# Kernel optimization log

Hardware: AMD Instinct MI355X
Metric: run time of the kernel (lower is better)

Reference implementation:

```python
"""Hybrid conditioned decoder trunk: 4 interleaved layers (FoX forgetting attention / chunked causal gMLP),
each followed by a causal depthwise-conv gated FFN; adaLN conditioning on every sub-layer; final RMSNorm.

Inputs:  x (BATCH, SEQ, D_MODEL) float32, c (BATCH, D_MODEL) float32, plus parameters.
Output:  (BATCH, SEQ, D_MODEL)
"""
import jax, jax.numpy as jnp
from jax import lax

D_MODEL = 2048
BATCH = 8
SEQ = 4096
DEPTH = 4

N_MIXERS = 2
N_A = (DEPTH + 1) // 2
N_B = DEPTH // 2
HEAD_DIM = 128
N_HEADS = D_MODEL // HEAD_DIM
Q_BLOCK = 128
CHUNK = 128
D_GM = D_MODEL
GM_GROUP = 128
N_GM_GROUPS = D_GM // GM_GROUP
D_FF = 5504
CONV_W = 3
EPS = 1e-6


def rms_norm(x, g):
    xf = x.astype(jnp.float32)
    y = xf * lax.rsqrt(jnp.mean(xf * xf, axis=-1, keepdims=True) + EPS)
    return (y * g.astype(jnp.float32)).astype(x.dtype)


def modulate(h, shift, scale):
    return h * (1 + scale[:, None, :]) + shift[:, None, :]


def fox_attention(h, w_in, b_f, w_o):
    """Forgetting attention: softmax(q k^T / sqrt(d) + F_t - F_s) v, F = cumsum(log sigmoid(forget logits))."""
    B, S, D = h.shape
    proj = h @ w_in
    q = proj[..., :D].reshape(B, S, N_HEADS, HEAD_DIM).transpose(0, 2, 1, 3)
    k = proj[..., D:2 * D].reshape(B, S, N_HEADS, HEAD_DIM).transpose(0, 2, 1, 3)
    v = proj[..., 2 * D:3 * D].reshape(B, S, N_HEADS, HEAD_DIM).transpose(0, 2, 1, 3)
    f_logit = (proj[..., 3 * D:] + b_f).astype(jnp.float32)
    log_f = jax.nn.log_sigmoid(f_logit)
    F = jnp.cumsum(log_f, axis=1).transpose(0, 2, 1)
    scale = HEAD_DIM ** -0.5
    outs = []
    for i in range(S // Q_BLOCK):
        lo, hi = i * Q_BLOCK, (i + 1) * Q_BLOCK
        qb = q[:, :, lo:hi]
        kb = k[:, :, :hi]
        vb = v[:, :, :hi]
        s = jnp.einsum('bhqd,bhkd->bhqk', qb, kb).astype(jnp.float32) * scale
        s = s + F[:, :, lo:hi, None] - F[:, :, None, :hi]
        q_pos = lo + jnp.arange(Q_BLOCK)
        k_pos = jnp.arange(hi)
        mask = k_pos[None, :] <= q_pos[:, None]
        s = jnp.where(mask, s, -jnp.inf)
        p = jax.nn.softmax(s, axis=-1).astype(v.dtype)
        outs.append(jnp.einsum('bhqk,bhkd->bhqd', p, vb))
    o = jnp.concatenate(outs, axis=2)
    o = o.transpose(0, 2, 1, 3).reshape(B, S, D)
    return o @ w_o


def chunked_gmlp(h, w_in, v_g, w_s, b_s, w_o):
    """gMLP spatial gating within 128-position chunks: u * (W_s v + b), W_s causal lower-triangular per group."""
    B, S, _ = h.shape
    z = jax.nn.gelu(h @ w_in)
    u, v = z[..., :D_GM], z[..., D_GM:]
    v = rms_norm(v, v_g)
    vc = v.reshape(B, S // CHUNK, CHUNK, N_GM_GROUPS, GM_GROUP)
    causal = jnp.tril(jnp.ones((CHUNK, CHUNK), dtype=w_s.dtype))
    w = w_s * causal[None]
    sv = jnp.einsum('gts,bnsgd->bntgd', w, vc)
    sv = sv + b_s.T[None, None, :, :, None]
    gated = u * sv.reshape(B, S, D_GM)
    return gated @ w_o


def conv_ffn(h, w_in, conv_w, conv_b, w_out):
    """Gated MLP with causal depthwise conv (width 3) between up-projection and activation."""
    a = h @ w_in
    S = a.shape[1]
    ap = jnp.pad(a, ((0, 0), (CONV_W - 1, 0), (0, 0)))
    a = (conv_w[0] * ap[:, 0:S] + conv_w[1] * ap[:, 1:S + 1]
         + conv_w[2] * ap[:, 2:S + 2] + conv_b)
    gate, up = a[..., :D_FF], a[..., D_FF:]
    return (jax.nn.silu(gate) * up) @ w_out


def setup_inputs(seed: int = 0) -> dict:
    key = jax.random.key(seed)
    ks = jax.random.split(key, 24)
    f32 = jnp.float32
    nrm = lambda k, shape, s: jax.random.normal(k, shape, f32) * s
    D = D_MODEL
    return {
        "x": nrm(ks[0], (BATCH, SEQ, D), 1.0),
        "c": nrm(ks[1], (BATCH, D), 1.0),
        "mod_w": nrm(ks[2], (DEPTH, D, 6 * D), 0.5 * D ** -0.5),
        "mod_b": nrm(ks[3], (DEPTH, 6 * D), 0.02),
        "mix_norm_g": 1.0 + nrm(ks[4], (DEPTH, D), 0.02),
        "ffn_norm_g": 1.0 + nrm(ks[5], (DEPTH, D), 0.02),
        "attn_w_in": nrm(ks[6], (N_A, D, 3 * D + N_HEADS), D ** -0.5),
        "attn_b_f": jax.random.uniform(ks[7], (N_A, N_HEADS), f32, 1.0, 6.0),
        "attn_w_o": nrm(ks[8], (N_A, D, D), D ** -0.5),
        "gm_w_in": nrm(ks[9], (N_B, D, 2 * D_GM), D ** -0.5),
        "gm_v_g": 1.0 + nrm(ks[10], (N_B, D_GM), 0.02),
        "gm_w_s": nrm(ks[11], (N_B, N_GM_GROUPS, CHUNK, CHUNK), CHUNK ** -0.5),
        "gm_b_s": 1.0 + nrm(ks[12], (N_B, N_GM_GROUPS, CHUNK), 0.1),
        "gm_w_o": nrm(ks[13], (N_B, D_GM, D), D_GM ** -0.5),
        "ffn_w_in": nrm(ks[14], (DEPTH, D, 2 * D_FF), D ** -0.5),
        "ffn_conv_w": nrm(ks[15], (DEPTH, CONV_W, 2 * D_FF), CONV_W ** -0.5),
        "ffn_conv_b": nrm(ks[16], (DEPTH, 2 * D_FF), 0.02),
        "ffn_w_out": nrm(ks[17], (DEPTH, D_FF, D), D_FF ** -0.5),
        "final_g": 1.0 + nrm(ks[18], (D,), 0.02),
    }


def reference(x, c, mod_w, mod_b, mix_norm_g, ffn_norm_g, attn_w_in, attn_b_f, attn_w_o,
              gm_w_in, gm_v_g, gm_w_s, gm_b_s, gm_w_o, ffn_w_in, ffn_conv_w, ffn_conv_b,
              ffn_w_out, final_g):
    c_act = jax.nn.silu(c)
    for i in range(DEPTH):
        mod = c_act @ mod_w[i] + mod_b[i]
        sh1, sc1, g1, sh2, sc2, g2 = jnp.split(mod, 6, axis=-1)
        h = modulate(rms_norm(x, mix_norm_g[i]), sh1, sc1)
        j = i // N_MIXERS
        if i % N_MIXERS == 0:
            y = fox_attention(h, attn_w_in[j], attn_b_f[j], attn_w_o[j])
        else:
            y = chunked_gmlp(h, gm_w_in[j], gm_v_g[j], gm_w_s[j], gm_b_s[j], gm_w_o[j])
        x = x + g1[:, None, :] * y
        h = modulate(rms_norm(x, ffn_norm_g[i]), sh2, sc2)
        x = x + g2[:, None, :] * conv_ffn(h, ffn_w_in[i], ffn_conv_w[i], ffn_conv_b[i], ffn_w_out[i])
    return rms_norm(x, final_g)
```

## Files before the change

kernel.hip:

```cpp
#include <hip/hip_runtime.h>
#include <hip/hip_bf16.h>
#include <cstdio>
#include <cstdint>
__device__ __forceinline__ int ltid() { int t = (int)threadIdx.x; asm volatile("" : "+v"(t)); return t; }
namespace pg8 {
#define PG8_LAS __attribute__((address_space(3)))
typedef unsigned short bf16_t;
typedef short bf16x8 __attribute__((ext_vector_type(8)));
typedef float f32x4 __attribute__((ext_vector_type(4)));
typedef unsigned u32x4 __attribute__((ext_vector_type(4)));
constexpr int BM = 256, BK = 64, HALF = 128, HTB = HALF * BK * 2  , STAGE_BYTES = 8 * HTB, NXCD = 8, WGM = 8;

__host__ __device__ __forceinline__ int lds_byte(int r, int c) { const int st = (r >> 4) * 2 + (c >> 5), rr = r & 15, cc = c & 31, ob = rr * 64 + cc * 2; return st * 1024 + (ob ^ (((ob >> 9) & 1) << 5)); }
__host__ __device__ __forceinline__ void stage_rc(int b, int& R, int& C) { const int st = b / 1024, sb = b % 1024, swz = sb ^ (((sb >> 9) & 1) << 5); R = (st >> 1) * 16 + swz / 64; C = (st & 1) * 32 + (swz % 64) / 2; }
__host__ __device__ __forceinline__ int perm32(int rho) { const int n = rho >> 4, i = rho & 15; return 8 * (i >> 2) + 4 * n + (i & 3); }

struct Unit { int pm, pn; };
struct Gemm { const bf16_t* A; const bf16_t* Bt; int M, N, K; };

struct StaticOrder {
    int nM, nN, nwg, G, c;
    __host__ __device__ void init(int M, int N, int G_, int c_) { nM = M / BM; nN = N / BM; nwg = nM * nN; G = G_; c = c_; }
    __host__ __device__ bool next(int i, Unit& u) const {
        const long L = (long)i * G + c; if (L >= nwg) return false;
// ... 319 lines not shown
#define SWRITE_HV(bf) do { *(bf16x8*)(V_lds + (bf) * SHM_V + vst0) = S.st_v0; *(bf16x8*)(V_lds + (bf) * SHM_V + vst1) = S.st_v1; } while (0)
#define SWRITE_H(bf) do { SWRITE_HV(bf); SWRITE_HK(bf); } while (0)
#define SLOAD_F(p, k0) do { S.sf0 = *(const f32x4*)ROW(p, k0, sr); S.sf1 = *(const f32x4*)(ROW(p, k0, sr) + 4);                \
                            S.sf2 = *(const f32x4*)ROW(p, k0, 32 + sr); S.sf3 = *(const f32x4*)(ROW(p, k0, 32 + sr) + 4); } while (0)
#define SWRITE_KF(bf) do { *(bf16x8*)(K_lds + (bf) * SHM_K + kws) = pack8(S.sf0, S.sf1); *(bf16x8*)(K_lds + (bf) * SHM_K + kws + 32 * 256) = pack8(S.sf2, S.sf3); } while (0)
#define SWRITE_VF(bf) do { *(bf16x8*)(V_lds + (bf) * SHM_V + vst0) = pack8(S.sf0, S.sf1); *(bf16x8*)(V_lds + (bf) * SHM_V + vst1) = pack8(S.sf2, S.sf3); } while (0)
template <class TIn, class TOut>
__device__ __forceinline__ void causal_swa_prime(const BlockRef<TIn, TOut>& cur, int W, char* lds, Seam<TIn>& S) {
    constexpr bool F32 = same_t<TIn, float>::v;
    const int tid = ltid(), wid = __builtin_amdgcn_readfirstlane(tid >> 6), lane = tid & 63, r32 = lane & 31, hi = lane >> 5;
    const int sr = tid >> 4, sc = (tid & 15) * 8, kws = KSWZ(sr, sc * 2); char* K_lds = lds + 2 * SHM_V;
    const int kb0 = swa_jlo(cur.P0, W) * KVBLK;
    for (int d0 = 0; d0 < 8; ++d0) S.qr[d0] = load8<TIn>(cur.Q + (size_t)(wid * QBLK + r32) * D + d0 * 16 + hi * 8);
    if constexpr (F32) { SLOAD_F((const float*)cur.K, kb0); VMW(); SWRITE_KF(0); SBAR(); SLOAD_F((const float*)cur.V, kb0); }
    else { SLOAD_H(cur.K, cur.V, kb0); VMW(); SWRITE_HK(0); }
    __syncthreads();
}
template <class TIn, class TOut>
__device__ __forceinline__ void causal_swa_block(const BlockRef<TIn, TOut>& cur, const BlockRef<TIn, TOut>& nxt, int skv, int W, char* lds, Seam<TIn>& S) {
    constexpr bool F32 = same_t<TIn, float>::v;
    const int tid = ltid(), wid = __builtin_amdgcn_readfirstlane(tid >> 6), lane = tid & 63, r32 = lane & 31, hi = lane >> 5;
    const int j_lo = swa_jlo(cur.P0, W);
    int j_hi = (cur.P0 + QB - 1) / KVBLK + 1; if (j_hi > skv / KVBLK) j_hi = skv / KVBLK;
    const int NT = j_hi - j_lo;
    const int kbn = swa_jlo(nxt.P0, W) * KVBLK;
    const int qlo = cur.P0 + wid * QBLK, qm = qlo + r32 - 4 * hi;
    char* V_lds = lds; char* K_lds = lds + 2 * SHM_V;
    float* ws = (float*)(lds + 2 * SHM_V + 2 * SHM_K) + wid * 64; float* li_l = ws, * al_l = ws + 32;
    float m_reg = -1e30f, l_reg = 0; f32x16 o[4] = {};
    float* fbuf = (float*)(lds + LDS_FB);
    { const int nk = cur.P0 + QB;
      for (int i4 = tid * 4; i4 < nk; i4 += 64 * NW * 4) *(f32x4*)(fbuf + i4) = *(const f32x4*)(cur.FB + i4);
      __syncthreads(); }
    const char* fbl = (const char*)fbuf + hi * 16;
    const int sr = tid >> 4, sc = (tid & 15) * 8, vst0 = v_st(sr, sc), vst1 = v_st(32 + sr, sc), kws = KSWZ(sr, sc * 2);
    const int vb0 = (int)(uintptr_t)V_lds + v_rd_base(lane);
    const TIn* Kh = cur.K; const TIn* Vh = cur.V;
#define RESC(a) do { if (__any((a) < 1.f)) { if (hi == 0) al_l[r32] = (a); asm volatile("s_waitcnt lgkmcnt(0)" ::: "memory");              \
                     for (int d_ = 0; d_ < 4; ++d_) for (int r = 0; r < 16; ++r) o[d_][r] *= al_l[crow(r, hi)]; } } while (0)
#define KBASE(t) ((j_lo + (t)) * KVBLK)
#define ACT(t) (KBASE(t) <= qlo + QBLK - 1 && KBASE(t) + KVBLK - 1 >= qlo - W + 1)
#define MASKT(P0_, P1_, t) do { const int kb_ = KBASE(t); if ((!SK || ACT(t)) && (kb_ + KVBLK - 1 > qlo || kb_ <= qlo + QBLK - 1 - W)) mask_tile(P0_, P1_, qm - kb_, (unsigned)W); } while (0)
    constexpr int NQL = F32 ? 16 : 8;
    constexpr bool SK = WSKIP && !F32;
#define SEAM_K0() do { VMWN(NQL); if constexpr (F32) { SWRITE_KF(0); SBAR(); SLOAD_F((const float*)nxt.V, kbn); } else { SWRITE_HK(0); } SBAR(); } while (0)
    f32x16 pA0, pA1, pB0, pB1; float mnA, mnB, alA, alB; bf16x8 pa0, pa1, pa2, pa3;
    if constexpr (F32) { VMW(); SWRITE_VF(0); SBAR(); } else { SWRITE_HV(0); SBAR(); }
    if (NT > 1) { if constexpr (F32) SLOAD_F((const float*)Kh, KBASE(1)); else SLOAD_H(Kh, Vh, KBASE(1)); }
    SBAR(); qkt<0, SK>(pA0, pA1, K_lds, r32, hi, S.qr, ACT(0), fbl + KBASE(0) * 4);
    if constexpr (F32) { if (NT > 1) { VMW(); SWRITE_KF(1); SBAR(); SLOAD_F((const float*)Vh, KBASE(1)); } }
    MASKT(pA0, pA1, 0); partialSM(pA0, pA1, m_reg, mnA, alA);
    if (NT > 1) { VMW(); if constexpr (F32) { SWRITE_VF(1); SBAR(); if (NT > 2) SLOAD_F((const float*)Kh, KBASE(2)); } else SWRITE_H(1); }
    __syncthreads();
#define HALF_STEP(PX0, PX1, mnX, alX, PY0, PY1, alY, t, KB, VB, SB) do {                                                      \
        SBAR(); qkt<KB, SK>(PX0, PX1, K_lds, r32, hi, S.qr, ACT(t), fbl + KBASE(t) * 4);                                             \
        finishSM(PY0, PY1, alY, l_reg, pa0, pa1, pa2, pa3); SBAR();                                                           \
        if ((t) + 1 < NT) { if constexpr (F32) { VMW(); SWRITE_KF(SB); SBAR(); SLOAD_F((const float*)Vh, KBASE((t) + 1)); }  \
                            else { SLOAD_H(Kh, Vh, KBASE((t) + 1)); } SBAR(); }                                               \
        pv_tile<VB, SK>(o, vb0, pa0, pa1, pa2, pa3, ACT((t) - 1)); MASKT(PX0, PX1, (t)); partialSM(PX0, PX1, m_reg, mnX, alX);                                        \
        __syncthreads();                                                                                                      \
        if ((t) + 1 < NT) { VMW(); if constexpr (F32) { SWRITE_VF(SB); SBAR(); if ((t) + 2 < NT) SLOAD_F((const float*)Kh, KBASE((t) + 2)); } \
                            else { SWRITE_H(SB); } }                                                                          \
        RESC(alX); __syncthreads(); } while (0)
    for (int t = 1; t + 1 < NT; t += 2) {
        HALF_STEP(pB0, pB1, mnB, alB, pA0, pA1, alA, t, 1, 0, 0);
        HALF_STEP(pA0, pA1, mnA, alA, pB0, pB1, alB, t + 1, 0, 1, 1);
    }
    const bool even = (NT & 1) == 0;
    if (even) { SBAR(); qkt<1, SK>(pB0, pB1, K_lds, r32, hi, S.qr, ACT(NT - 1), fbl + KBASE(NT - 1) * 4); SBAR(); }
#define QROW(e) (nxt.Q + (size_t)(wid * QBLK + r32) * D + ((e) >> 1) * 16 + hi * 8 + ((e) & 1) * 4)
    if constexpr (F32) { SLOAD_F((const float*)nxt.K, kbn); SBAR();
#pragma unroll
        for (int e = 0; e < 8; ++e) S.tq[e] = *(const f32x4*)QROW(e); }
    else { SLOAD_H(nxt.K, nxt.V, kbn); SBAR();
#pragma unroll
        for (int d0 = 0; d0 < 8; ++d0) S.qr[d0] = load8<TIn>(nxt.Q + (size_t)(wid * QBLK + r32) * D + d0 * 16 + hi * 8); }
    SBAR();
    finishSM(pA0, pA1, alA, l_reg, pa0, pa1, pa2, pa3); SBAR();
    if constexpr (F32) {
#pragma unroll
        for (int e = 8; e < 16; ++e) S.tq[e] = *(const f32x4*)QROW(e); SBAR(); }
#undef QROW
    pv_tile<0, SK>(o, vb0, pa0, pa1, pa2, pa3, ACT(even ? NT - 2 : NT - 1));
    if (even) { MASKT(pB0, pB1, NT - 1); partialSM(pB0, pB1, m_reg, mnB, alB); __syncthreads(); RESC(alB);
        finishSM(pB0, pB1, alB, l_reg, pa0, pa1, pa2, pa3); SBAR(); pv_tile<1, SK>(o, vb0, pa0, pa1, pa2, pa3, ACT(NT - 1)); }
    SBAR(); SEAM_K0();
    if (hi == 0) li_l[r32] = l_reg; asm volatile("s_waitcnt lgkmcnt(0)" ::: "memory");
    float rli[16];
#pragma unroll
    for (int r = 0; r < 16; ++r) rli[r] = __builtin_amdgcn_rcpf(li_l[crow(r, hi)]);
    TOut* Ow = cur.O + (size_t)(wid * QBLK) * OPITCH;
#pragma unroll
    for (int r = 0; r < 16; ++r) { const int orow = crow(r, hi);
#pragma unroll
        for (int d0 = 0; d0 < 4; ++d0) { const float v = o[d0][r] * rli[r];
            if constexpr (same_t<TOut, float>::v) { Ow[(size_t)orow * OPITCH + d0 * 32 + r32] = v; }
            else { const float vn = __shfl_xor(v, 1);
                   if ((r32 & 1) == 0) *(unsigned*)(Ow + (size_t)orow * OPITCH + d0 * 32 + r32) = cvtpk(v, vn); } } }
    if constexpr (F32) {
#pragma unroll
        for (int d0 = 0; d0 < 8; ++d0) S.qr[d0] = pack8(S.tq[2 * d0], S.tq[2 * d0 + 1]); }
    __syncthreads();
#undef RESC
#undef KBASE
#undef ACT
#undef MASKT
#undef SEAM_K0
#undef HALF_STEP
}
#undef ROW
#undef VMW
#undef VMWN
#undef SLOAD_H
#undef SWRITE_HK
#undef SWRITE_HV
#undef SWRITE_H
#undef SLOAD_F
#undef SWRITE_KF
#undef SWRITE_VF
constexpr int NQB = SQ / QB, NXI = NQB / 2, NITEMS = NXI * B * H;
struct SwaItem { int bh, qb0, qb1; };
__device__ __forceinline__ SwaItem swa_decode(int L) { SwaItem it; it.bh = L / NXI; const int x = L - it.bh * NXI; it.qb0 = x; it.qb1 = NQB - 1 - x; return it; }
template <class TIn, class TOut>
__device__ __forceinline__ BlockRef<TIn, TOut> swa_ref(const SwaItem& it, int pass, const TIn* Q, const TIn* K, const TIn* V, TOut* O, const float* FB) {
    const int qb = pass ? it.qb1 : it.qb0;
    BlockRef<TIn, TOut> r;
    r.Q = Q + ((size_t)it.bh * SQ + (size_t)qb * QB) * D;
    r.O = O + ((size_t)(it.bh / H) * SQ + (size_t)qb * QB) * OPITCH + (it.bh % H) * D;
    r.K = K + (size_t)it.bh * SKV * D; r.V = V + (size_t)it.bh * SKV * D; r.FB = FB + (size_t)it.bh * SKV; r.P0 = qb * QB;
    return r;
}
__device__ __forceinline__ void att_phase(char* lds, const bf16* Q, const bf16* K, const bf16* V, bf16* O, const float* FB, int wg, int nwg) {
    int L = wg; if (L >= NITEMS) return;
    SwaItem it = swa_decode(L); int pass = 0;
    BlockRef<bf16, bf16> cur = swa_ref<bf16, bf16>(it, 0, Q, K, V, O, FB);
    Seam<bf16> S;
    causal_swa_prime<bf16, bf16>(cur, WINDOW, lds, S);
    for (;;) {
        const bool more_pass = pass == 0 && it.qb1 != it.qb0, more_item = L + nwg < NITEMS, last = !more_pass && !more_item;
        SwaItem itn = it; int passn = pass + 1, Ln = L;
        if (!more_pass) { passn = 0; Ln = more_item ? L + nwg : L; itn = swa_decode(Ln); }
        const BlockRef<bf16, bf16> nxt = last ? cur : swa_ref<bf16, bf16>(itn, passn, Q, K, V, O, FB);
        causal_swa_block<bf16, bf16>(cur, nxt, SKV, WINDOW, lds, S);
        if (last) break;
        cur = nxt; it = itn; pass = passn; L = Ln;
    }
}
}
constexpr int DM = 2048, NBATCH = 8, SEQ = 4096, DEPTH = 4, NHEAD = 16, HDIM = 128, DFF = 5504, NFF2 = 2 * DFF, MTOK = NBATCH * SEQ;
constexpr int NQKVF = 3 * DM + NHEAD;
constexpr float EPS = 1e-6f;
constexpr int NWAVES = 8;
#ifndef MK_PER_PHASE
#define MK_PER_PHASE 1
#endif
constexpr size_t MiB = 1u << 20;
constexpr size_t WS_CTL = 0, CTL_ZERO_BYTES = 1 * MiB;
constexpr size_t WS_MOD = 1 * MiB;
constexpr size_t WS_LOGF = 3 * MiB;
constexpr size_t WS_FB = 5 * MiB;
constexpr size_t WS_VRSTD = 7 * MiB;
constexpr size_t WS_WF = 7 * MiB + 512 * 1024;
constexpr size_t WS_WQKV = 8 * MiB;
constexpr size_t WS_WO = 56 * MiB;
constexpr size_t WS_WGI = 72 * MiB;
constexpr size_t WS_WGO = 104 * MiB;
constexpr size_t WS_WF1 = 120 * MiB;
constexpr size_t WS_WF2 = 292 * MiB;
constexpr size_t WS_H = 378 * MiB;
constexpr size_t WS_R = 506 * MiB;
constexpr size_t WS_END = WS_R + 688 * MiB;
constexpr int CW_TMO = 0, CW_BAR = 4096;

constexpr int RING_OFF = 0, RING_BYTES = 131072;
constexpr int LDSCTL_OFF = 143360, MISC_OFF = LDSCTL_OFF + 320;
constexpr int LDS_BYTES = 147456;

#define GAS __attribute__((address_space(1)))
#define LAS __attribute__((address_space(3)))
typedef unsigned short bf16;
typedef unsigned v4u __attribute__((ext_vector_type(4)));
typedef unsigned v2u __attribute__((ext_vector_type(2)));
typedef float f32x4 __attribute__((ext_vector_type(4)));
typedef short bf16x8 __attribute__((ext_vector_type(8)));
typedef GAS unsigned gu32;
#define RLX_AGENT __ATOMIC_RELAXED, __HIP_MEMORY_SCOPE_AGENT
#define LDS_WAIT() asm volatile("s_waitcnt lgkmcnt(0)" ::: "memory")
#define VM_WAIT() asm volatile("s_waitcnt vmcnt(0)" ::: "memory")
__device__ __forceinline__ unsigned f2bf(float f) { unsigned u = __builtin_bit_cast(unsigned, f); return (u + 0x7fffu + ((u >> 16) & 1u)) >> 16; }
__device__ __forceinline__ unsigned pk2(float lo, float hi) { return f2bf(lo) | (f2bf(hi) << 16); }
__device__ __forceinline__ float bf2f(unsigned short b) { return __builtin_bit_cast(float, (unsigned)b << 16); }
__device__ __forceinline__ float bflo(unsigned w) { return __builtin_bit_cast(float, w << 16); }
__device__ __forceinline__ float bfhi(unsigned w) { return __builtin_bit_cast(float, w & 0xffff0000u); }
#define XB_TMO      128
#define XB_XCNT(j)  (256  + 64 * (j))
#define XB_XSUB(j)  (1280 + 64 * (j))
#define XB_XGEN(j)  (2304 + 64 * (j))
#define XB_TOP      3328
#define XB_TOPGEN   3392
#define XCD_BAR_WORDS 3456
#define XB_SPIN_CAP (1u << 18)

__device__ __forceinline__ unsigned xb_ld(unsigned* p)              { return __hip_atomic_load(p, __ATOMIC_RELAXED, __HIP_MEMORY_SCOPE_AGENT); }
__device__ __forceinline__ unsigned xb_add(unsigned* p, unsigned v) { return __hip_atomic_fetch_add(p, v, __ATOMIC_RELAXED, __HIP_MEMORY_SCOPE_AGENT); }
__device__ __forceinline__ unsigned xb_xcc_id() { return (unsigned)__builtin_amdgcn_s_getreg((3 << 11) | 20) & 0xFu; }
#define XB_SPIN(cond, bar) do { unsigned _sp = 0; while (cond) { __builtin_amdgcn_s_sleep(1); \
    if ((++_sp & 255u) == 0u) { if (xb_ld(&(bar)[XB_TMO])) break; if (_sp > XB_SPIN_CAP) { atomicAdd(&(bar)[XB_TMO], 1u); break; } } } } while (0)

struct XcdBarrier {
    unsigned* bar; unsigned x;
    volatile LAS unsigned* st;
};

__device__ __forceinline__ XcdBarrier xcd_barrier_post(unsigned* bar, volatile LAS unsigned* st) {
    XcdBarrier b; b.bar = bar; b.x = xb_xcc_id(); b.st = st;
    if (threadIdx.x == 0) (void)xb_add(&bar[XB_XCNT(b.x)], 1u);
    return b;
}
__device__ __forceinline__ void xcd_barrier_complete(unsigned* bar, unsigned x, unsigned& nloc, unsigned& nx) {
    const unsigned G = gridDim.x * gridDim.y * gridDim.z;
    unsigned sum, cnt, mine, sp = 0u;
    for (;;) {
        sum = 0u; cnt = 0u; mine = 0u;
#pragma unroll
        for (unsigned j = 0; j < 16; ++j) { const unsigned c = xb_ld(&bar[XB_XCNT(j)]); sum += c; cnt += (c > 0u) ? 1u : 0u; mine = (j == x) ? c : mine; }
        if (sum == G) break;
        __builtin_amdgcn_s_sleep(1);
        if ((++sp & 255u) == 0u) { if (xb_ld(&bar[XB_TMO])) break; if (sp > XB_SPIN_CAP) { atomicAdd(&bar[XB_TMO], 1u); break; } }
    }
    nloc = mine > 0u ? mine : 1u; nx = cnt > 0u ? cnt : 1u;
}

__device__ __forceinline__ void xcd_barrier(const XcdBarrier& b) {
    asm volatile("s_waitcnt vmcnt(0)" ::: "memory");
    __syncthreads();
    if (threadIdx.x == 0) {
        unsigned* bar = b.bar;
        __builtin_amdgcn_s_waitcnt(0);
        unsigned nloc = b.st[0], nx = b.st[1];
        if (nloc == 0u) { xcd_barrier_complete(bar, b.x, nloc, nx); b.st[0] = nloc; b.st[1] = nx; }
        const unsigned old = xb_add(&bar[XB_XSUB(b.x)], 1u);
        const unsigned gen = old / nloc;
        if (old + 1u == (gen + 1u) * nloc) {
            __builtin_amdgcn_fence(__ATOMIC_RELEASE, "agent");
            asm volatile("s_waitcnt vmcnt(0)" ::: "memory");
            const unsigned og = xb_add(&bar[XB_TOP], 1u);
            const unsigned tg = og / nx;
            if (og + 1u == (tg + 1u) * nx) xb_add(&bar[XB_TOPGEN], 1u);
            else XB_SPIN(xb_ld(&bar[XB_TOPGEN]) == tg, bar);
            __builtin_amdgcn_fence(__ATOMIC_ACQUIRE, "agent");
            xb_add(&bar[XB_XGEN(b.x)], 1u);
            asm volatile("s_waitcnt vmcnt(0)" ::: "memory");
        } else {
            XB_SPIN(xb_ld(&bar[XB_XGEN(b.x)]) == gen, bar);
            __builtin_amdgcn_fence(__ATOMIC_ACQUIRE, "agent");
            asm volatile("s_waitcnt vmcnt(0)" ::: "memory");
        }
    }
    __syncthreads();
}
struct Frame {
    LAS unsigned char* lds; char* ldsg;
    volatile LAS unsigned* MISC;
    gu32* ctl;
    int tid, lane, wave, vcu, G, bid;
    const GAS float* const __attribute__((address_space(4)))* inp;
    GAS float* outg; GAS unsigned char* wsg;
    __device__ __forceinline__ const float* in(int i) const { return (const float*)inp[i]; }
};
enum { IN_X = 0, IN_C, IN_MODW, IN_MODB, IN_MIXG, IN_FFNG, IN_AWIN, IN_ABF, IN_AWO, IN_GWIN, IN_GVG, IN_GWS, IN_GBS, IN_GWO, IN_FWIN, IN_FCW, IN_FCB, IN_FWOUT, IN_FING };
__device__ __forceinline__ bool relaunder(Frame& F) { int t = F.tid; asm volatile("" : "+v"(t)); F.tid = t; F.lane = t & 63;
    asm volatile("" : "+s"(F.bid), "+s"(F.G), "+s"(F.vcu), "+s"(F.wave)); asm volatile("" : "+s"(F.inp), "+s"(F.wsg), "+s"(F.outg)); return true; }
__device__ __forceinline__ float wave_sum(float v) {
#pragma unroll
    for (int o = 1; o < 64; o <<= 1) v += __shfl_xor(v, o);
    return v;
}
__device__ __forceinline__ void transpose_item(const float* W, int ldw, int K, bf16* WT, int k0, int n0, int dst_row0, int ncols, LAS float* scr, int lane) {
    const int nl = lane & 31;
#pragma unroll 8
    for (int i = 0; i < 32; ++i) { const int kk = 2 * i + (lane >> 5); if (nl < ncols) scr[kk * 33 + nl] = W[(size_t)(k0 + kk) * ldw + n0 + nl]; }
    LDS_WAIT(); asm volatile("" ::: "memory");
    const int c = lane & 7;
#pragma unroll
    for (int j = 0; j < 4; ++j) { const int n = (lane >> 3) + 8 * j; const LAS float* s = scr + (8 * c) * 33 + n;
        if (n < ncols) { v4u o; o.x = pk2(s[0 * 33], s[1 * 33]); o.y = pk2(s[2 * 33], s[3 * 33]); o.z = pk2(s[4 * 33], s[5 * 33]); o.w = pk2(s[6 * 33], s[7 * 33]);
            *(GAS v4u*)(WT + (size_t)(dst_row0 + n) * K + k0 + 8 * c) = o; } }
    LDS_WAIT(); asm volatile("" ::: "memory");
}
__device__ __forceinline__ void pro_phase(Frame& F) {
    {
        LAS float* cact = (LAS float*)(F.lds + RING_OFF);
        LAS float* red = (LAS float*)(F.lds + RING_OFF + 65536);
        float* mod = (float*)((unsigned char*)F.wsg + WS_MOD);
        for (int item = F.bid; item < 192; item += F.G) {
            for (int idx = F.tid; idx < NBATCH * DM; idx += NWAVES * 64) { const int b = idx >> 11, k = idx & 2047; const float v = F.in(IN_C)[idx]; cact[k * 8 + b] = v / (1.0f + __expf(-v)); }
            __syncthreads();
            const int i = item / 48, nbase = (item % 48) * 256;
            const float* wp = F.in(IN_MODW) + ((size_t)i * DM + F.wave * 256) * 12288 + nbase + F.lane * 4;
            f32x4 acc[8];
#pragma unroll
            for (int b = 0; b < 8; ++b) acc[b] = (f32x4){0.f, 0.f, 0.f, 0.f};
#pragma unroll 8
            for (int kk = 0; kk < 256; ++kk) {
                const f32x4 w = *(const GAS f32x4*)(wp + (size_t)kk * 12288);
                const LAS f32x4* cp = (const LAS f32x4*)(cact + (F.wave * 256 + kk) * 8);
                const f32x4 c0 = cp[0], c1 = cp[1];
                acc[0] += w * c0.x; acc[1] += w * c0.y; acc[2] += w * c0.z; acc[3] += w * c0.w;
                acc[4] += w * c1.x; acc[5] += w * c1.y; acc[6] += w * c1.z; acc[7] += w * c1.w;
            }
#pragma unroll
            for (int b = 0; b < 8; ++b) *(LAS f32x4*)(red + (F.wave * 8 + b) * 256 + F.lane * 4) = acc[b];
            __syncthreads();
            for (int o = F.tid; o < 2048; o += NWAVES * 64) { const int b = o >> 8, col = o & 255; float s = 0.f;
#pragma unroll
                for (int w = 0; w < 8; ++w) s += red[(w * 8 + b) * 256 + col];
                mod[((size_t)i * 8 + b) * 12288 + nbase + col] = s + F.in(IN_MODB)[i * 12288 + nbase + col]; }
            __syncthreads();
        }
    }
    LAS float* scr = (LAS float*)(F.lds + RING_OFF + F.wave * 16384);
    const int gw = F.vcu * NWAVES + F.wave, NGW = F.G * NWAVES;
    constexpr int I_QKV = 32 * 192, I_F = 32, I_O = 32 * 64, I_GI = 32 * 128, I_GO = 32 * 64, I_F1 = 32 * 344, I_F2 = 86 * 64;
    constexpr int NITEMS = 2 * (I_QKV + I_F + I_O + I_GI + I_GO) + 4 * (I_F1 + I_F2);
    bf16* Wqkv = (bf16*)((unsigned char*)F.wsg + WS_WQKV); bf16* Wf = (bf16*)((unsigned char*)F.wsg + WS_WF); bf16* Wo = (bf16*)((unsigned char*)F.wsg + WS_WO); bf16* Wgi = (bf16*)((unsigned char*)F.wsg + WS_WGI);
    bf16* Wgo = (bf16*)((unsigned char*)F.wsg + WS_WGO); bf16* Wf1 = (bf16*)((unsigned char*)F.wsg + WS_WF1); bf16* Wf2 = (bf16*)((unsigned char*)F.wsg + WS_WF2);
    for (int it = gw; it < NITEMS; it += NGW) {
        int r = it;
        if (r < 2 * I_QKV) { const int j = r / I_QKV, q = r % I_QKV, kb = q / 192, nb = q % 192;
            transpose_item(F.in(IN_AWIN) + (size_t)j * DM * NQKVF, NQKVF, DM, Wqkv + (size_t)j * 6144 * DM, 64 * kb, 32 * nb, 32 * nb, 32, scr, F.lane); continue; } r -= 2 * I_QKV;
        if (r < 2 * I_F) { const int j = r / I_F, kb = r % I_F;
            transpose_item(F.in(IN_AWIN) + (size_t)j * DM * NQKVF, NQKVF, DM, Wf + (size_t)j * 16 * DM, 64 * kb, 6144, 0, 16, scr, F.lane); continue; } r -= 2 * I_F;
        if (r < 2 * I_O) { const int j = r / I_O, q = r % I_O, kb = q / 64, nb = q % 64;
            transpose_item(F.in(IN_AWO) + (size_t)j * DM * DM, DM, DM, Wo + (size_t)j * DM * DM, 64 * kb, 32 * nb, 32 * nb, 32, scr, F.lane); continue; } r -= 2 * I_O;
        if (r < 2 * I_GI) { const int j = r / I_GI, q = r % I_GI, kb = q / 128, nb = q % 128;
            transpose_item(F.in(IN_GWIN) + (size_t)j * DM * 4096, 4096, DM, Wgi + (size_t)j * 4096 * DM, 64 * kb, 32 * nb, 32 * nb, 32, scr, F.lane); continue; } r -= 2 * I_GI;
        if (r < 2 * I_GO) { const int j = r / I_GO, q = r % I_GO, kb = q / 64, nb = q % 64;
            transpose_item(F.in(IN_GWO) + (size_t)j * DM * DM, DM, DM, Wgo + (size_t)j * DM * DM, 64 * kb, 32 * nb, 32 * nb, 32, scr, F.lane); continue; } r -= 2 * I_GO;
        if (r < 4 * I_F1) { const int j = r / I_F1, q = r % I_F1, kb = q / 344, nb = q % 344;
            transpose_item(F.in(IN_FWIN) + (size_t)j * DM * NFF2, NFF2, DM, Wf1 + (size_t)j * NFF2 * DM, 64 * kb, 32 * nb, 32 * nb, 32, scr, F.lane); continue; } r -= 4 * I_F1;
        { const int j = r / I_F2, q = r % I_F2, kb = q / 64, nb = q % 64;
            transpose_item(F.in(IN_FWOUT) + (size_t)j * DFF * DM, DM, DFF, Wf2 + (size_t)j * DM * DFF, 64 * kb, 32 * nb, 32 * nb, 32, scr, F.lane); }
    }
}
__device__ __forceinline__ void norm_phase(Frame& F, const float* xin, const float* g, const float* shift, const float* scale, bf16* H) {
    const int gw = F.vcu * NWAVES + F.wave, NGW = F.G * NWAVES;
    for (int rb = gw; rb < MTOK / 16; rb += NGW) {
        const int b = (rb * 16) >> 12;
        f32x4 gs[8], sh[8];
#pragma unroll
        for (int j = 0; j < 8; ++j) { const int c4 = F.lane + 64 * j;
            gs[j] = ((const GAS f32x4*)g)[c4] * (((const GAS f32x4*)(scale + (size_t)b * 12288))[c4] + 1.0f); sh[j] = ((const GAS f32x4*)(shift + (size_t)b * 12288))[c4]; }
        for (int r = 0; r < 16; ++r) { const size_t row = (size_t)rb * 16 + r;
            const GAS f32x4* xr = (const GAS f32x4*)(xin + row * DM) + F.lane;
            f32x4 v[8]; float ss = 0.f;
#pragma unroll
            for (int j = 0; j < 8; ++j) { v[j] = xr[64 * j]; ss += (v[j].x * v[j].x + v[j].y * v[j].y) + (v[j].z * v[j].z + v[j].w * v[j].w); }
            const float rstd = 1.0f / sqrtf(wave_sum(ss) * (1.0f / DM) + EPS);
            GAS v2u* o8 = (GAS v2u*)(H + row * DM) + F.lane;
#pragma unroll
            for (int j = 0; j < 8; ++j) { const f32x4 o = v[j] * rstd * gs[j] + sh[j]; v2u w; w.x = pk2(o.x, o.y); w.y = pk2(o.z, o.w); o8[64 * j] = w; } }
    }
}
__device__ __forceinline__ void normf_phase(Frame& F, float* x, const float* g) {
    const int gw = F.vcu * NWAVES + F.wave, NGW = F.G * NWAVES;
    for (int rb = gw; rb < MTOK / 16; rb += NGW) {
        f32x4 gs[8];
#pragma unroll
        for (int j = 0; j < 8; ++j) gs[j] = ((const GAS f32x4*)g)[F.lane + 64 * j];
        for (int r = 0; r < 16; ++r) { const size_t row = (size_t)rb * 16 + r;
            GAS f32x4* xr = (GAS f32x4*)(x + row * DM) + F.lane;
            f32x4 v[8]; float ss = 0.f;
#pragma unroll
            for (int j = 0; j < 8; ++j) { v[j] = xr[64 * j]; ss += (v[j].x * v[j].x + v[j].y * v[j].y) + (v[j].z * v[j].z + v[j].w * v[j].w); }
            const float rstd = 1.0f / sqrtf(wave_sum(ss) * (1.0f / DM) + EPS);
#pragma unroll
            for (int j = 0; j < 8; ++j) xr[64 * j] = v[j] * rstd * gs[j]; }
    }
}
__device__ __forceinline__ void fg_phase(Frame& F, const bf16* H, const bf16* Wf, const float* bfv, float* LOGF) {
    const int gw = F.vcu * NWAVES + F.wave, NGW = F.G * NWAVES, fr = F.lane & 15, fq = F.lane >> 4;
    for (int rb = gw; rb < MTOK / 16; rb += NGW) {
        const GAS bf16x8* ap = (const GAS bf16x8*)(H + ((size_t)rb * 16 + fr) * DM + fq * 8);
        const GAS bf16x8* bp = (const GAS bf16x8*)(Wf + (size_t)fr * DM + fq * 8);
        f32x4 acc = (f32x4){0.f, 0.f, 0.f, 0.f};
#pragma unroll 8
        for (int ks = 0; ks < 64; ++ks) acc = __builtin_amdgcn_mfma_f32_16x16x32_bf16(bp[ks * 4], ap[ks * 4], acc, 0, 0, 0);
        const f32x4 bb = *(const GAS f32x4*)(bfv + 4 * fq); f32x4 o;
#pragma unroll
        for (int i = 0; i < 4; ++i) { const float z = acc[i] + bb[i]; o[i] = fminf(z, 0.f) - log1pf(__expf(-fabsf(z))); }
        *(GAS f32x4*)(LOGF + ((size_t)rb * 16 + fr) * 16 + 4 * fq) = o;
    }
}
__device__ __forceinline__ void cum_phase(Frame& F, const float* LOGF, float* FB) {
    const int gw = F.vcu * NWAVES + F.wave, NGW = F.G * NWAVES;
    for (int bh = gw; bh < NBATCH * NHEAD; bh += NGW) { const int b = bh >> 4, h = bh & 15;
        const float* p = LOGF + ((size_t)b * SEQ + F.lane * 64) * 16 + h;
        float v[64]; float s = 0.f;
#pragma unroll
        for (int i = 0; i < 64; ++i) { s += p[i * 16]; v[i] = s; }
        float incl = s;
#pragma unroll
        for (int o = 1; o < 64; o <<= 1) { const float t = __shfl_up(incl, o); if (F.lane >= o) incl += t; }
        const float excl = incl - s;
        GAS f32x4* q = (GAS f32x4*)(FB + (size_t)bh * SEQ + F.lane * 64);
#pragma unroll
        for (int i = 0; i < 16; ++i) q[i] = (f32x4){-(excl + v[4 * i]) * 1.4426950408889634f, -(excl + v[4 * i + 1]) * 1.4426950408889634f, -(excl + v[4 * i + 2]) * 1.4426950408889634f, -(excl + v[4 * i + 3]) * 1.4426950408889634f};
    }
}
__device__ __forceinline__ void vstat_phase(Frame& F, const bf16* Z, float* VRSTD) {
    const int gw = F.vcu * NWAVES + F.wave, NGW = F.G * NWAVES;
    for (int rb = gw; rb < MTOK / 16; rb += NGW)
        for (int r = 0; r < 16; ++r) { const size_t row = (size_t)rb * 16 + r;
            const GAS v4u* vp = (const GAS v4u*)(Z + row * 4096 + 2048) + F.lane; float ss = 0.f;
#pragma unroll
            for (int j = 0; j < 4; ++j) { const v4u w = vp[64 * j];
#pragma unroll
                for (int e = 0; e < 4; ++e) { const float a = bflo(w[e]), c = bfhi(w[e]); ss += a * a + c * c; } }
            const float rstd = 1.0f / sqrtf(wave_sum(ss) * (1.0f / DM) + EPS);
            if (F.lane == 0) VRSTD[row] = rstd; }
}
__device__ __forceinline__ void gate_phase(Frame& F, const bf16* Z, const float* VRSTD, const float* vg, const float* Ws, const float* bs, bf16* GT) {
    LAS float* Wl = (LAS float*)(F.lds + RING_OFF);
    LAS float* vn = (LAS float*)(F.lds + RING_OFF + 66048);
    const int t = 64 * (F.wave & 1) + F.lane, dg = F.wave >> 1;
    for (int item = F.bid; item < (MTOK / 128) * 16; item += F.G) {
        const int ch = item >> 4, g = item & 15; const size_t row0 = (size_t)ch * 128;
        for (int idx = F.tid; idx < 128 * 128; idx += NWAVES * 64) { const int tt = idx >> 7, s = idx & 127; const float w = Ws[((size_t)g * 128 + tt) * 128 + s]; Wl[tt * 129 + s] = (s <= tt) ? w : 0.f; }
        for (int idx = F.tid; idx < 128 * 16; idx += NWAVES * 64) { const int s = idx >> 4, d8 = (idx & 15) * 8;
            const v4u w = *(const GAS v4u*)(Z + (row0 + s) * 4096 + 2048 + g * 128 + d8); const float rs = VRSTD[row0 + s];
            const f32x4 g0 = *(const GAS f32x4*)(vg + g * 128 + d8), g1 = *(const GAS f32x4*)(vg + g * 128 + d8 + 4);
            *(LAS f32x4*)(vn + s * 128 + d8) = (f32x4){bflo(w.x) * rs * g0.x, bfhi(w.x) * rs * g0.y, bflo(w.y) * rs * g0.z, bfhi(w.y) * rs * g0.w};
            *(LAS f32x4*)(vn + s * 128 + d8 + 4) = (f32x4){bflo(w.z) * rs * g1.x, bfhi(w.z) * rs * g1.y, bflo(w.w) * rs * g1.z, bfhi(w.w) * rs * g1.w}; }
        __syncthreads();
        f32x4 acc[8];
#pragma unroll
        for (int i = 0; i < 8; ++i) acc[i] = (f32x4){0.f, 0.f, 0.f, 0.f};
        const int smax = 64 * (F.wave & 1) + 63;
        for (int s = 0; s <= smax; ++s) { const float w = Wl[t * 129 + s]; const LAS f32x4* vr = (const LAS f32x4*)(vn + s * 128 + dg * 32);
#pragma unroll
            for (int i = 0; i < 8; ++i) acc[i] += vr[i] * w; }
        const float bias = bs[g * 128 + t];
        const GAS v4u* up = (const GAS v4u*)(Z + (row0 + t) * 4096 + g * 128 + dg * 32);
        GAS v4u* op = (GAS v4u*)(GT + (row0 + t) * DM + g * 128 + dg * 32);
#pragma unroll
        for (int i = 0; i < 4; ++i) { const v4u uw = up[i]; const f32x4 a0 = acc[2 * i] + bias, a1 = acc[2 * i + 1] + bias; v4u o;
            o.x = pk2(bflo(uw.x) * a0.x, bfhi(uw.x) * a0.y); o.y = pk2(bflo(uw.y) * a0.z, bfhi(uw.y) * a0.w);
            o.z = pk2(bflo(uw.z) * a1.x, bfhi(uw.z) * a1.y); o.w = pk2(bflo(uw.w) * a1.z, bfhi(uw.w) * a1.w); op[i] = o; }
        __syncthreads();
    }
}
__device__ __forceinline__ void conv_phase(Frame& F, const bf16* A, int tok0, int rows, const float* cw, const float* cb, bf16* ACT) {
    const int nitems = (rows / 16) * (DFF / 8);
    for (int item = F.bid * (NWAVES * 64) + F.tid; item < nitems; item += F.G * NWAVES * 64) {
        const int run = item / (DFF / 8), c8 = (item % (DFF / 8)) * 8, r0 = run * 16, t0 = (tok0 + r0) & (SEQ - 1);
        float wg[3][8], wu[3][8], bg[8], bu[8];
#pragma unroll
        for (int j = 0; j < 3; ++j)
#pragma unroll
            for (int e = 0; e < 8; ++e) { wg[j][e] = cw[j * NFF2 + c8 + e]; wu[j][e] = cw[j * NFF2 + DFF + c8 + e]; }
#pragma unroll
        for (int e = 0; e < 8; ++e) { bg[e] = cb[c8 + e]; bu[e] = cb[DFF + c8 + e]; }
        float g2[8], g1[8], u2[8], u1[8];
        if (t0 >= 2) { const v4u a = *(const GAS v4u*)(A + (size_t)(r0 - 2) * NFF2 + c8), bq = *(const GAS v4u*)(A + (size_t)(r0 - 1) * NFF2 + c8);
                       const v4u c = *(const GAS v4u*)(A + (size_t)(r0 - 2) * NFF2 + DFF + c8), d = *(const GAS v4u*)(A + (size_t)(r0 - 1) * NFF2 + DFF + c8);
#pragma unroll
            for (int e = 0; e < 4; ++e) { g2[2 * e] = bflo(a[e]); g2[2 * e + 1] = bfhi(a[e]); g1[2 * e] = bflo(bq[e]); g1[2 * e + 1] = bfhi(bq[e]);
                                          u2[2 * e] = bflo(c[e]); u2[2 * e + 1] = bfhi(c[e]); u1[2 * e] = bflo(d[e]); u1[2 * e + 1] = bfhi(d[e]); } }
        else {
#pragma unroll
            for (int e = 0; e < 8; ++e) { g2[e] = 0.f; g1[e] = 0.f; u2[e] = 0.f; u1[e] = 0.f; } }
        for (int r = 0; r < 16; ++r) {
            const v4u a = *(const GAS v4u*)(A + (size_t)(r0 + r) * NFF2 + c8), c = *(const GAS v4u*)(A + (size_t)(r0 + r) * NFF2 + DFF + c8);
            float g0[8], u0[8], o[8];
#pragma unroll
            for (int e = 0; e < 4; ++e) { g0[2 * e] = bflo(a[e]); g0[2 * e + 1] = bfhi(a[e]); u0[2 * e] = bflo(c[e]); u0[2 * e + 1] = bfhi(c[e]); }
#pragma unroll
            for (int e = 0; e < 8; ++e) { const float cg = wg[0][e] * g2[e] + wg[1][e] * g1[e] + wg[2][e] * g0[e] + bg[e], cu = wu[0][e] * u2[e] + wu[1][e] * u1[e] + wu[2][e] * u0[e] + bu[e];
                o[e] = cg / (1.0f + __expf(-cg)) * cu; g2[e] = g1[e]; g1[e] = g0[e]; u2[e] = u1[e]; u1[e] = u0[e]; }
            v4u w; w.x = pk2(o[0], o[1]); w.y = pk2(o[2], o[3]); w.z = pk2(o[4], o[5]); w.w = pk2(o[6], o[7]);
            *(GAS v4u*)(ACT + (size_t)(tok0 + r0 + r) * DFF + c8) = w; }
    }
}
constexpr int NPHASE = 1 + DEPTH * 11 + 1;
struct Args { const float* in[19]; float* out; unsigned char* ws; int ph_lo, ph_hi; };
static_assert(sizeof(Args) == 19 * 8 + 8 + 8 + 8, "Args has no padding bytes");
#ifndef MK_EN
#define MK_EN 0xffffffffu
#endif
#define EN(k) (((MK_EN) >> (k)) & 1u)
#define W_MOD   ((float*)((unsigned char*)F.wsg + WS_MOD))
#define W_H     ((bf16*)((unsigned char*)F.wsg + WS_H))
#define W_Q     ((bf16*)((unsigned char*)F.wsg + WS_R))
#define W_K     ((bf16*)((unsigned char*)F.wsg + WS_R + 128 * MiB))
#define W_V     ((bf16*)((unsigned char*)F.wsg + WS_R + 256 * MiB))
#define W_Z     ((bf16*)((unsigned char*)F.wsg + WS_R))
#define W_A     ((bf16*)((unsigned char*)F.wsg + WS_R))
#define W_ACT   ((bf16*)((unsigned char*)F.wsg + WS_R + 344 * MiB))
#define W_LOGF  ((float*)((unsigned char*)F.wsg + WS_LOGF))
#define W_FB    ((float*)((unsigned char*)F.wsg + WS_FB))
#define W_VRSTD ((float*)((unsigned char*)F.wsg + WS_VRSTD))
#define W_MODI  (W_MOD + (size_t)i * 8 * 12288)
#define X_IN    ((i == 0) ? F.in(IN_X) : (const float*)(float*)F.outg)
__global__ void __launch_bounds__(NWAVES * 64, 2) mega_fwd(Args args) {
    extern __shared__ __attribute__((aligned(16))) unsigned char lds[];
    Frame F;
    F.lds = (LAS unsigned char*)lds; F.ldsg = (char*)lds;
    F.MISC = (volatile LAS unsigned*)(F.lds + MISC_OFF);
    F.tid = threadIdx.x; F.lane = F.tid & 63; F.wave = __builtin_amdgcn_readfirstlane(F.tid >> 6);
    F.G = gridDim.x; F.bid = blockIdx.x; { const int bx = blockIdx.x; F.vcu = (F.G % 8 == 0) ? (bx % 8) * (F.G / 8) + bx / 8 : bx; }
    F.inp = (const GAS float* const __attribute__((address_space(4)))*)__builtin_amdgcn_kernarg_segment_ptr();
    F.wsg = (GAS unsigned char*)args.ws; F.ctl = (gu32*)(args.ws + WS_CTL); F.outg = (GAS float*)args.out;
    for (int u = F.tid; u < (LDS_BYTES - LDSCTL_OFF) / 4; u += NWAVES * 64) ((LAS unsigned*)(F.lds + LDSCTL_OFF))[u] = 0u;
    __syncthreads();
    XcdBarrier bar; bar.bar = (unsigned*)(F.ctl + CW_BAR); bar.x = 0; bar.st = nullptr;
    if (!MK_PER_PHASE) bar = xcd_barrier_post((unsigned*)(F.ctl + CW_BAR), F.MISC + 8);
    const int lo = args.ph_lo, hi = args.ph_hi;
    int ph = 0;
#define RUN() (lo <= ph && ph < hi && relaunder(F))
#define SEAM() do { if (!MK_PER_PHASE) { if (lo <= ph && ph + 1 < hi) xcd_barrier(bar); } ++ph; } while (0)

    if (EN(0) && RUN()) pro_phase(F);
    SEAM();
    for (int i = 0; i < DEPTH; ++i) {
        const int j = i >> 1;
        if (EN(1) && RUN()) norm_phase(F, X_IN, F.in(IN_MIXG) + i * DM, W_MODI, W_MODI + DM, W_H);
        SEAM();
        if ((i & 1) == 0) {
            if (EN(2) && RUN()) {
                fg_phase(F, W_H, (const bf16*)((unsigned char*)F.wsg + WS_WF) + (size_t)j * 16 * DM, F.in(IN_ABF) + j * 16, W_LOGF);
                pg8::Gemm g{W_H, (const bf16*)((unsigned char*)F.wsg + WS_WQKV) + (size_t)j * 6144 * DM, MTOK, 6144, DM}; pg8::StaticOrder S; S.init(MTOK, 6144, F.G, F.bid);
                pg8::EpiQKV E{W_Q, (size_t)(64 * MiB), fox::QSCALE};
                pg8::gemm_phase<pg8::EpiQKV, pg8::StaticOrder, true, true>(F.lds + RING_OFF, g, S, E);
            }
            SEAM();
            if (EN(3) && RUN()) cum_phase(F, W_LOGF, W_FB);
            SEAM();
            if (EN(4) && RUN()) fox::att_phase(F.ldsg + RING_OFF, (const fox::bf16*)W_Q, (const fox::bf16*)W_K, (const fox::bf16*)W_V, (fox::bf16*)W_H, W_FB, F.bid, F.G);
            SEAM();
            if (EN(5) && RUN()) {
                pg8::Gemm g{W_H, (const bf16*)((unsigned char*)F.wsg + WS_WO) + (size_t)j * DM * DM, MTOK, DM, DM}; pg8::StaticOrder S; S.init(MTOK, DM, F.G, F.bid);
                pg8::EpiRes E{X_IN, (float*)F.outg, W_MODI + 2 * DM, 12288};
                pg8::gemm_phase<pg8::EpiRes, pg8::StaticOrder, true, true>(F.lds + RING_OFF, g, S, E);
            }
            SEAM();
        } else {
            if (EN(6) && RUN()) {
                pg8::Gemm g{W_H, (const bf16*)((unsigned char*)F.wsg + WS_WGI) + (size_t)j * 4096 * DM, MTOK, 4096, DM}; pg8::StaticOrder S; S.init(MTOK, 4096, F.G, F.bid);
                pg8::EpiStore<1> E{W_Z, 4096};
                pg8::gemm_phase<pg8::EpiStore<1>, pg8::StaticOrder, true, true>(F.lds + RING_OFF, g, S, E);
            }
            SEAM();
            if (EN(7) && RUN()) vstat_phase(F, W_Z, W_VRSTD);
            SEAM();
            if (EN(8) && RUN()) gate_phase(F, W_Z, W_VRSTD, F.in(IN_GVG) + j * DM, F.in(IN_GWS) + (size_t)j * 16 * 128 * 128, F.in(IN_GBS) + j * 16 * 128, W_H);
            SEAM();
            if (EN(9) && RUN()) {
                pg8::Gemm g{W_H, (const bf16*)((unsigned char*)F.wsg + WS_WGO) + (size_t)j * DM * DM, MTOK, DM, DM}; pg8::StaticOrder S; S.init(MTOK, DM, F.G, F.bid);
                pg8::EpiRes E{X_IN, (float*)F.outg, W_MODI + 2 * DM, 12288};
                pg8::gemm_phase<pg8::EpiRes, pg8::StaticOrder, true, true>(F.lds + RING_OFF, g, S, E);
            }
            SEAM();
        }
        if (EN(10) && RUN()) norm_phase(F, (float*)F.outg, F.in(IN_FFNG) + i * DM, W_MODI + 3 * DM, W_MODI + 4 * DM, W_H);
        SEAM();
        for (int half = 0; half < 2; ++half) {
            if (EN(11) && RUN()) {
                pg8::Gemm g{W_H + (size_t)half * (MTOK / 2) * DM, (const bf16*)((unsigned char*)F.wsg + WS_WF1) + (size_t)i * NFF2 * DM, MTOK / 2, NFF2, DM}; pg8::StaticOrder S; S.init(MTOK / 2, NFF2, F.G, F.bid);
                pg8::EpiStore<0> E{W_A, NFF2};
                pg8::gemm_phase<pg8::EpiStore<0>, pg8::StaticOrder, true, true>(F.lds + RING_OFF, g, S, E);
            }
            SEAM();
            if (EN(12) && RUN()) conv_phase(F, W_A, half * (MTOK / 2), MTOK / 2, F.in(IN_FCW) + (size_t)i * 3 * NFF2, F.in(IN_FCB) + (size_t)i * NFF2, W_ACT);
            SEAM();
        }
        if (EN(13) && RUN()) {
            pg8::Gemm g{W_ACT, (const bf16*)((unsigned char*)F.wsg + WS_WF2) + (size_t)i * DM * DFF, MTOK, DM, DFF}; pg8::StaticOrder S; S.init(MTOK, DM, F.G, F.bid);
            pg8::EpiRes E{(float*)F.outg, (float*)F.outg, W_MODI + 5 * DM, 12288};
            pg8::gemm_phase<pg8::EpiRes, pg8::StaticOrder, true, true>(F.lds + RING_OFF, g, S, E);
        }
        SEAM();
    }
    if (EN(14) && RUN()) normf_phase(F, (float*)F.outg, F.in(IN_FING));
#undef RUN
#undef SEAM
}

extern "C" void kernel_launch(void* const* d_in, const int* in_sizes, int n_in, void* d_out, int out_size, void* d_ws, size_t ws_size, hipStream_t stream) {
    static int grid = 0;
    if (grid == 0) {
        if (n_in != 19 || out_size != MTOK * DM || ws_size < WS_END) { fprintf(stderr, "kernel_launch: unexpected shapes (n_in %d, out %d, ws %zu < %zu)\n", n_in, out_size, ws_size, (size_t)WS_END); grid = -1; return; }
        int dev = 0, cus = 0, per_cu = 0;
        if (hipGetDevice(&dev) != hipSuccess || hipDeviceGetAttribute(&cus, hipDeviceAttributeMultiprocessorCount, dev) != hipSuccess) { grid = -1; return; }
        if (hipFuncSetAttribute((const void*)mega_fwd, hipFuncAttributeMaxDynamicSharedMemorySize, LDS_BYTES) != hipSuccess) { fprintf(stderr, "kernel_launch: hipFuncSetAttribute failed\n"); grid = -1; return; }
        if (hipOccupancyMaxActiveBlocksPerMultiprocessor(&per_cu, (const void*)mega_fwd, NWAVES * 64, LDS_BYTES) != hipSuccess || per_cu < 1) { fprintf(stderr, "kernel_launch: occupancy query says %d\n", per_cu); }
        (void)hipGetLastError();
        grid = cus;
    }
    if (grid < 0) return;
    if (hipMemsetAsync((char*)d_ws + WS_CTL, 0, CTL_ZERO_BYTES, stream) != hipSuccess) return;
    Args a{};
    for (int i = 0; i < 19; ++i) a.in[i] = (const float*)d_in[i];
    a.out = (float*)d_out; a.ws = (unsigned char*)d_ws;
#if MK_PER_PHASE
    for (int p = 0; p < NPHASE; ++p) { a.ph_lo = p; a.ph_hi = p + 1; hipLaunchKernelGGL(mega_fwd, dim3(grid), dim3(NWAVES * 64), LDS_BYTES, stream, a); }
#else
    a.ph_lo = 0; a.ph_hi = NPHASE; hipLaunchKernelGGL(mega_fwd, dim3(grid), dim3(NWAVES * 64), LDS_BYTES, stream, a);
#endif
}
```

Before: 15.83 ms.

## Switch to single persistent megakernel with grid barriers and LDS-stashed frame state

Flips MK_PER_PHASE to 0 so the fused forward runs as one persistent launch that synchronises phases with the XCD-hierarchical global barrier, instead of one launch per phase. To keep register pressure down across the long kernel, block id, grid size, virtual CU index and the kernarg, workspace and output pointers are stored once in LDS and reloaded via readfirstlane before each phase and barrier. The barrier atomics are explicitly cast to global address space. This aims to remove per-phase launch overhead but adds software grid-barrier spin cost and relies on all blocks being co-resident, otherwise it risks deadlock or timeout.

```diff
diff --git a/kernel.hip b/kernel.hip
--- a/kernel.hip
+++ b/kernel.hip
@@ -495,7 +495,7 @@
 constexpr float EPS = 1e-6f;
 constexpr int NWAVES = 8;
 #ifndef MK_PER_PHASE
-#define MK_PER_PHASE 1
+#define MK_PER_PHASE 0
 #endif
 constexpr size_t MiB = 1u << 20;
 constexpr size_t WS_CTL = 0, CTL_ZERO_BYTES = 1 * MiB;
@@ -544,11 +544,11 @@
 #define XCD_BAR_WORDS 3456
 #define XB_SPIN_CAP (1u << 18)
 
-__device__ __forceinline__ unsigned xb_ld(unsigned* p)              { return __hip_atomic_load(p, __ATOMIC_RELAXED, __HIP_MEMORY_SCOPE_AGENT); }
-__device__ __forceinline__ unsigned xb_add(unsigned* p, unsigned v) { return __hip_atomic_fetch_add(p, v, __ATOMIC_RELAXED, __HIP_MEMORY_SCOPE_AGENT); }
+__device__ __forceinline__ unsigned xb_ld(unsigned* p)              { return __hip_atomic_load((GAS unsigned*)p, __ATOMIC_RELAXED, __HIP_MEMORY_SCOPE_AGENT); }
+__device__ __forceinline__ unsigned xb_add(unsigned* p, unsigned v) { return __hip_atomic_fetch_add((GAS unsigned*)p, v, __ATOMIC_RELAXED, __HIP_MEMORY_SCOPE_AGENT); }
 __device__ __forceinline__ unsigned xb_xcc_id() { return (unsigned)__builtin_amdgcn_s_getreg((3 << 11) | 20) & 0xFu; }
 #define XB_SPIN(cond, bar) do { unsigned _sp = 0; while (cond) { __builtin_amdgcn_s_sleep(1); \
-    if ((++_sp & 255u) == 0u) { if (xb_ld(&(bar)[XB_TMO])) break; if (_sp > XB_SPIN_CAP) { atomicAdd(&(bar)[XB_TMO], 1u); break; } } } } while (0)
+    if ((++_sp & 255u) == 0u) { if (xb_ld(&(bar)[XB_TMO])) break; if (_sp > XB_SPIN_CAP) { xb_add(&(bar)[XB_TMO], 1u); break; } } } } while (0)
 
 struct XcdBarrier {
     unsigned* bar; unsigned x;
@@ -569,7 +569,7 @@
         for (unsigned j = 0; j < 16; ++j) { const unsigned c = xb_ld(&bar[XB_XCNT(j)]); sum += c; cnt += (c > 0u) ? 1u : 0u; mine = (j == x) ? c : mine; }
         if (sum == G) break;
         __builtin_amdgcn_s_sleep(1);
-        if ((++sp & 255u) == 0u) { if (xb_ld(&bar[XB_TMO])) break; if (sp > XB_SPIN_CAP) { atomicAdd(&bar[XB_TMO], 1u); break; } }
+        if ((++sp & 255u) == 0u) { if (xb_ld(&bar[XB_TMO])) break; if (sp > XB_SPIN_CAP) { xb_add(&bar[XB_TMO], 1u); break; } }
     }
     nloc = mine > 0u ? mine : 1u; nx = cnt > 0u ? cnt : 1u;
 }
@@ -605,15 +605,21 @@
 struct Frame {
     LAS unsigned char* lds; char* ldsg;
     volatile LAS unsigned* MISC;
-    gu32* ctl;
     int tid, lane, wave, vcu, G, bid;
     const GAS float* const __attribute__((address_space(4)))* inp;
     GAS float* outg; GAS unsigned char* wsg;
     __device__ __forceinline__ const float* in(int i) const { return (const float*)inp[i]; }
 };
 enum { IN_X = 0, IN_C, IN_MODW, IN_MODB, IN_MIXG, IN_FFNG, IN_AWIN, IN_ABF, IN_AWO, IN_GWIN, IN_GVG, IN_GWS, IN_GBS, IN_GWO, IN_FWIN, IN_FCW, IN_FCB, IN_FWOUT, IN_FING };
-__device__ __forceinline__ bool relaunder(Frame& F) { int t = F.tid; asm volatile("" : "+v"(t)); F.tid = t; F.lane = t & 63;
-    asm volatile("" : "+s"(F.bid), "+s"(F.G), "+s"(F.vcu), "+s"(F.wave)); asm volatile("" : "+s"(F.inp), "+s"(F.wsg), "+s"(F.outg)); return true; }
+enum { MW_BID = 16, MW_G, MW_VCU, MW_INP, MW_INP_HI, MW_WS, MW_WS_HI, MW_OUT, MW_OUT_HI };
+__device__ __forceinline__ unsigned misc_rd(const Frame& F, int k) { return (unsigned)__builtin_amdgcn_readfirstlane((int)F.MISC[k]); }
+__device__ __forceinline__ bool relaunder(Frame& F) {
+    int t = (int)threadIdx.x; asm volatile("" : "+v"(t)); F.tid = t; F.lane = t & 63; F.wave = __builtin_amdgcn_readfirstlane(t >> 6);
+    F.bid = (int)misc_rd(F, MW_BID); F.G = (int)misc_rd(F, MW_G); F.vcu = (int)misc_rd(F, MW_VCU);
+    F.inp = (const GAS float* const __attribute__((address_space(4)))*)(((unsigned long long)misc_rd(F, MW_INP_HI) << 32) | misc_rd(F, MW_INP));
+    F.wsg = (GAS unsigned char*)(((unsigned long long)misc_rd(F, MW_WS_HI) << 32) | misc_rd(F, MW_WS));
+    F.outg = (GAS float*)(((unsigned long long)misc_rd(F, MW_OUT_HI) << 32) | misc_rd(F, MW_OUT));
+    return true; }
 __device__ __forceinline__ float wave_sum(float v) {
 #pragma unroll
     for (int o = 1; o < 64; o <<= 1) v += __shfl_xor(v, o);
@@ -850,18 +856,20 @@
     Frame F;
     F.lds = (LAS unsigned char*)lds; F.ldsg = (char*)lds;
     F.MISC = (volatile LAS unsigned*)(F.lds + MISC_OFF);
-    F.tid = threadIdx.x; F.lane = F.tid & 63; F.wave = __builtin_amdgcn_readfirstlane(F.tid >> 6);
-    F.G = gridDim.x; F.bid = blockIdx.x; { const int bx = blockIdx.x; F.vcu = (F.G % 8 == 0) ? (bx % 8) * (F.G / 8) + bx / 8 : bx; }
-    F.inp = (const GAS float* const __attribute__((address_space(4)))*)__builtin_amdgcn_kernarg_segment_ptr();
-    F.wsg = (GAS unsigned char*)args.ws; F.ctl = (gu32*)(args.ws + WS_CTL); F.outg = (GAS float*)args.out;
-    for (int u = F.tid; u < (LDS_BYTES - LDSCTL_OFF) / 4; u += NWAVES * 64) ((LAS unsigned*)(F.lds + LDSCTL_OFF))[u] = 0u;
+    for (int u = threadIdx.x; u < (LDS_BYTES - LDSCTL_OFF) / 4; u += NWAVES * 64) ((LAS unsigned*)(F.lds + LDSCTL_OFF))[u] = 0u;
     __syncthreads();
-    XcdBarrier bar; bar.bar = (unsigned*)(F.ctl + CW_BAR); bar.x = 0; bar.st = nullptr;
-    if (!MK_PER_PHASE) bar = xcd_barrier_post((unsigned*)(F.ctl + CW_BAR), F.MISC + 8);
+    if (threadIdx.x == 0) {
+        const int G = gridDim.x, bx = blockIdx.x; const unsigned long long kp = (unsigned long long)__builtin_amdgcn_kernarg_segment_ptr(), wp = (unsigned long long)args.ws, op = (unsigned long long)args.out;
+        F.MISC[MW_BID] = (unsigned)bx; F.MISC[MW_G] = (unsigned)G; F.MISC[MW_VCU] = (unsigned)((G % 8 == 0) ? (bx % 8) * (G / 8) + bx / 8 : bx);
+        F.MISC[MW_INP] = (unsigned)kp; F.MISC[MW_INP_HI] = (unsigned)(kp >> 32); F.MISC[MW_WS] = (unsigned)wp; F.MISC[MW_WS_HI] = (unsigned)(wp >> 32); F.MISC[MW_OUT] = (unsigned)op; F.MISC[MW_OUT_HI] = (unsigned)(op >> 32);
+    }
+    __syncthreads();
+    XcdBarrier bar; bar.bar = (unsigned*)(args.ws + WS_CTL) + CW_BAR; bar.x = 0; bar.st = nullptr;
+    if (!MK_PER_PHASE) bar = xcd_barrier_post((unsigned*)(args.ws + WS_CTL) + CW_BAR, F.MISC + 8);
     const int lo = args.ph_lo, hi = args.ph_hi;
     int ph = 0;
 #define RUN() (lo <= ph && ph < hi && relaunder(F))
-#define SEAM() do { if (!MK_PER_PHASE) { if (lo <= ph && ph + 1 < hi) xcd_barrier(bar); } ++ph; } while (0)
+#define SEAM() do { if (!MK_PER_PHASE) { if (lo <= ph && ph + 1 < hi) { relaunder(F); bar.bar = (unsigned*)((unsigned char*)F.wsg + WS_CTL) + CW_BAR; asm volatile("" : "+s"(bar.x)); xcd_barrier(bar); } } ++ph; } while (0)
 
     if (EN(0) && RUN()) pro_phase(F);
     SEAM();
```

New measurement: 15.79 ms. About the same (-0.2%).
